# Optimization experiments

Measured on AMD Instinct MI355X. Metric: run time of the kernel, lower is better.

Reference implementation:

```python
import math
import numpy as np
import jax
import jax.numpy as jnp
from jax import lax

D_MODEL = 1024
BATCH = 2
SEQ = 8192
DEPTH = 2

NORM_EPS = 1e-6
D_FF = 2816
FFN_RES_SCALE = 0.5

REL_BUCKETS = 32
REL_MAX_DIST = 128

GDN_HEADS = 4
GDN_DK = 128
GDN_DV = 128
GDN_CONV = 4
GDN_CHUNK = 64

NSA_HEADS = 8
NSA_GROUPS = 2
NSA_DK = 96
NSA_DV = 64
CMP_LEN = 32
CMP_STRIDE = 16
CMP_HIDDEN = 256
SEL_LEN = 64
SEL_TOPK = 16
WINDOW = 512
Q_BLOCK = 128

GLA_HEADS = 4
GLA_DK = 64
GLA_DV = 128
GLA_RANK = 16
GLA_TAU = 16
GLA_CHUNK = 16

N_BRANCH = 3
MASK_VALUE = -1e30

IN_COLUMNS = (
    ('gdn_q', GDN_HEADS * GDN_DK),
    ('gdn_k', GDN_HEADS * GDN_DK),
    ('gdn_v', GDN_HEADS * GDN_DV),
    ('gdn_z', GDN_HEADS * GDN_DV),
    ('gdn_b', GDN_HEADS),
    ('gdn_a', GDN_HEADS),
    ('nsa_q', NSA_HEADS * NSA_DK),
    ('nsa_kv_cmp', NSA_GROUPS * (NSA_DK + NSA_DV)),
    ('nsa_kv_sel', NSA_GROUPS * (NSA_DK + NSA_DV)),
    ('nsa_kv_win', NSA_GROUPS * (NSA_DK + NSA_DV)),
    ('nsa_gate', 3 * NSA_HEADS),
    ('gla_q', GLA_HEADS * GLA_DK),
    ('gla_k', GLA_HEADS * GLA_DK),
    ('gla_v', GLA_HEADS * GLA_DV),
    ('gla_r', GLA_HEADS * GLA_DV),
    ('gla_a', GLA_RANK),
    ('merge_gate', N_BRANCH * D_MODEL),
)
D_IN = sum(width for _, width in IN_COLUMNS)


def rms_norm(x, w, eps=NORM_EPS):
    xf = x.astype(jnp.float32)
    y = xf * lax.rsqrt(jnp.mean(xf * xf, axis=-1, keepdims=True) + eps)
    return (y * w.astype(jnp.float32)).astype(x.dtype)


def l2_normalize(t, eps=1e-6):
    t = t.astype(jnp.float32)
    return t * lax.rsqrt(jnp.sum(t * t, axis=-1, keepdims=True) + eps)


def swiglu(h, w_gate_up, w_down):
    g, u = jnp.split(h @ w_gate_up, 2, axis=-1)
    return (jax.nn.silu(g) * u) @ w_down


def macaron_ffn(x, norm_pre, w_gate_up, w_down, norm_post):
    y = swiglu(rms_norm(x, norm_pre), w_gate_up, w_down)
    return x + FFN_RES_SCALE * rms_norm(y, norm_post)


def split_columns(p):
    out = {}
    off = 0
    for name, width in IN_COLUMNS:
        out[name] = p[..., off:off + width]
        off += width
    return out


def rel_bucket(dist):
    n = jnp.maximum(dist, 0)
    max_exact = REL_BUCKETS // 2
    nf = jnp.maximum(n, 1).astype(jnp.float32)
    large = max_exact + (jnp.log(nf / max_exact) / math.log(REL_MAX_DIST / max_exact)
                         * (REL_BUCKETS - max_exact)).astype(jnp.int32)
    large = jnp.minimum(large, REL_BUCKETS - 1)
    return jnp.where(n < max_exact, n, large)


def causal_depthwise_conv(x, w):
    k_width, ch = w.shape
    return lax.conv_general_dilated(
        x, w[:, None, :].astype(x.dtype), window_strides=(1,),
        padding=[(k_width - 1, 0)], dimension_numbers=('NWC', 'WIO', 'NWC'),
        feature_group_count=ch)


def gated_deltanet(q, k, v, z, b, a, conv_w, a_log, dt_bias, norm_w):
    B, S, _ = q.shape
    H, dk, dv, C = GDN_HEADS, GDN_DK, GDN_DV, GDN_CHUNK
    N = S // C
    f32 = jnp.float32
    qkv = jax.nn.silu(causal_depthwise_conv(jnp.concatenate([q, k, v], axis=-1), conv_w))
    q, k, v = jnp.split(qkv, [H * dk, 2 * H * dk], axis=-1)
    q = l2_normalize(q.reshape(B, S, H, dk)) * dk ** -0.5
    k = l2_normalize(k.reshape(B, S, H, dk))
    v = v.reshape(B, S, H, dv)
    beta = jax.nn.sigmoid(b.astype(f32))
    g = -jnp.exp(a_log.astype(f32)) * jax.nn.softplus(a.astype(f32) + dt_bias.astype(f32))

    def chunk(t):
        return t.reshape(B, N, C, H, -1).transpose(0, 3, 1, 2, 4).astype(f32)

    qc, kc, vc = chunk(q), chunk(k), chunk(v)
    gc = jnp.cumsum(chunk(g[..., None])[..., 0], axis=-1)
    bc = chunk(beta[..., None])[..., 0]
    lower = jnp.tril(jnp.ones((C, C), bool))
    decay = jnp.exp(jnp.where(lower, gc[..., :, None] - gc[..., None, :], -jnp.inf))
    eye = jnp.eye(C, dtype=f32)
    kb = kc * bc[..., None]
    lmat = jnp.einsum('bhnid,bhnjd->bhnij', kb, kc) * decay * (1.0 - eye)
    rhs = jnp.concatenate([vc * bc[..., None], kb * jnp.exp(gc)[..., None]], axis=-1)
    sol = lax.linalg.triangular_solve(lmat + eye, rhs, left_side=True, lower=True)
    u, w = sol[..., :dv], sol[..., dv:]
    attn = jnp.einsum('bhnid,bhnjd->bhnij', qc, kc) * decay
    q_dec = qc * jnp.exp(gc)[..., None]
    k_dec = kc * jnp.exp(gc[..., -1:] - gc)[..., None]
    c_dec = jnp.exp(gc[..., -1])

    def step(state, xs):
        attn_n, u_n, w_n, q_n, k_n, d_n = xs
        v_new = u_n - jnp.einsum('bhcd,bhde->bhce', w_n, state)
        o = jnp.einsum('bhcd,bhde->bhce', q_n, state) + jnp.einsum('bhij,bhje->bhie', attn_n, v_new)
        state = state * d_n[..., None, None] + jnp.einsum('bhcd,bhce->bhde', k_n, v_new)
        return state, o

    xs = tuple(jnp.moveaxis(t, 2, 0) for t in (attn, u, w, q_dec, k_dec, c_dec))
    _, o = lax.scan(step, jnp.zeros((B, H, dk, dv), f32), xs)
    o = jnp.moveaxis(o, 0, 2).transpose(0, 2, 3, 1, 4).reshape(B, S, H, dv)
    o = rms_norm(o, norm_w) * jax.nn.silu(z.reshape(B, S, H, dv).astype(f32))
    return o.reshape(B, S, H * dv)


def compress_blocks(t, pe, w1, w2):
    B, S, G, d = t.shape
    n_seg = S // CMP_STRIDE
    r = CMP_LEN // CMP_STRIDE
    n_cmp = n_seg - r + 1
    seg = t.reshape(B, n_seg, CMP_STRIDE, G, d)
    blocks = jnp.concatenate([seg[:, j:j + n_cmp] for j in range(r)], axis=2)
    blocks = blocks + pe[None, None, :, None, :]
    flat = blocks.transpose(0, 1, 3, 2, 4).reshape(B, n_cmp, G, CMP_LEN * d)
    return jax.nn.gelu(flat @ w1) @ w2


def native_sparse_attention(q, kv_cmp, kv_sel, kv_win, gate_logits, rel_bias,
                            pe_k, w1_k, w2_k, pe_v, w1_v, w2_v):
    B, S, _ = q.shape
    G, HPG = NSA_GROUPS, NSA_HEADS // NSA_GROUPS
    dk, dv = NSA_DK, NSA_DV
    f32 = jnp.float32
    n_q = S // Q_BLOCK
    n_cmp = (S - CMP_LEN) // CMP_STRIDE + 1
    n_sel = S // SEL_LEN
    k_top = min(SEL_TOPK, n_sel)
    scale = dk ** -0.5

    def split_kv(kv):
        kv = kv.reshape(B, S, G, dk + dv)
        return kv[..., :dk], kv[..., dk:]

    k_c, v_c = split_kv(kv_cmp)
    k_s, v_s = split_kv(kv_sel)
    k_w, v_w = split_kv(kv_win)
    k_cmp = compress_blocks(k_c, pe_k, w1_k, w2_k)
    v_cmp = compress_blocks(v_c, pe_v, w1_v, w2_v)
    k_blk = k_s.reshape(B, n_sel, SEL_LEN, G, dk).transpose(0, 3, 1, 2, 4)
    v_blk = v_s.reshape(B, n_sel, SEL_LEN, G, dv).transpose(0, 3, 1, 2, 4)
    pad = ((0, 0), (WINDOW, 0), (0, 0), (0, 0))
    k_wp, v_wp = jnp.pad(k_w, pad), jnp.pad(v_w, pad)

    cmp_end = jnp.arange(n_cmp) * CMP_STRIDE + CMP_LEN - 1
    c_start = np.arange(n_cmp) * CMP_STRIDE
    s_start = np.arange(n_sel) * SEL_LEN
    overlap = jnp.asarray(((c_start[:, None] < s_start[None, :] + SEL_LEN)
                           & (c_start[:, None] + CMP_LEN > s_start[None, :])).astype(np.float32))
    tbl = rel_bias.astype(f32)
    tbl_g = tbl.reshape(REL_BUCKETS, G, HPG).transpose(1, 0, 2)
    bi = jnp.arange(B)[:, None, None, None]
    gi = jnp.arange(G)[None, None, :, None]
    sel_ids = jnp.arange(n_sel)
    kw_off = jnp.arange(WINDOW + Q_BLOCK) - WINDOW

    def head_bias(dist):
        bias = tbl[rel_bucket(dist)]
        return bias.reshape(dist.shape[0], dist.shape[1], G, HPG).transpose(2, 3, 0, 1)

    def block(args):
        i, qb, gb = args
        q0 = i * Q_BLOCK
        t = q0 + jnp.arange(Q_BLOCK)
        dist_c = t[:, None] - cmp_end[None, :]
        valid_c = dist_c >= 0
        s_c = jnp.einsum('bghqd,bngd->bghqn', qb, k_cmp).astype(f32) * scale + head_bias(dist_c)
        p_c = jax.nn.softmax(jnp.where(valid_c, s_c, MASK_VALUE), axis=-1)
        p_c = p_c * jnp.any(valid_c, axis=-1)[:, None]
        o_c = jnp.einsum('bghqn,bngd->bqghd', p_c.astype(v_cmp.dtype), v_cmp)
        imp = jnp.einsum('bghqn,ns->bqgs', p_c, overlap)
        blk_t = (t // SEL_LEN)[:, None]
        forced = (sel_ids == 0) | (sel_ids == blk_t) | (sel_ids == blk_t - 1)
        future = sel_ids > blk_t
        imp = jnp.where(forced[:, None, :], jnp.inf, jnp.where(future[:, None, :], -jnp.inf, imp))
        _, sel = lax.top_k(imp, k_top)
        k_g = k_blk[bi, gi, sel].reshape(B, Q_BLOCK, G, k_top * SEL_LEN, dk)
        v_g = v_blk[bi, gi, sel].reshape(B, Q_BLOCK, G, k_top * SEL_LEN, dv)
        pos = (sel[..., None] * SEL_LEN + jnp.arange(SEL_LEN)).reshape(B, Q_BLOCK, G, k_top * SEL_LEN)
        dist_s = t[None, :, None, None] - pos
        bias_s = tbl_g[gi, rel_bucket(dist_s)].transpose(0, 2, 4, 1, 3)
        s_s = jnp.einsum('bghqd,bqgsd->bghqs', qb, k_g).astype(f32) * scale + bias_s
        valid_s = (dist_s >= 0).transpose(0, 2, 1, 3)[:, :, None]
        p_s = jax.nn.softmax(jnp.where(valid_s, s_s, MASK_VALUE), axis=-1)
        o_s = jnp.einsum('bghqs,bqgsd->bqghd', p_s.astype(v_g.dtype), v_g)
        k_wb = lax.dynamic_slice_in_dim(k_wp, q0, WINDOW + Q_BLOCK, axis=1)
        v_wb = lax.dynamic_slice_in_dim(v_wp, q0, WINDOW + Q_BLOCK, axis=1)
        kpos = q0 + kw_off
        dist_w = t[:, None] - kpos[None, :]
        valid_w = (dist_w >= 0) & (dist_w < WINDOW) & (kpos[None, :] >= 0)
        s_w = jnp.einsum('bghqd,bkgd->bghqk', qb, k_wb).astype(f32) * scale + head_bias(dist_w)
        p_w = jax.nn.softmax(jnp.where(valid_w, s_w, MASK_VALUE), axis=-1)
        o_w = jnp.einsum('bghqk,bkgd->bqghd', p_w.astype(v_wb.dtype), v_wb)
        gb = gb.reshape(B, Q_BLOCK, G, HPG, 3)
        o = gb[..., 0:1] * o_c + gb[..., 1:2] * o_s + gb[..., 2:3] * o_w
        return o.reshape(B, Q_BLOCK, NSA_HEADS * dv)

    qb = q.reshape(B, n_q, Q_BLOCK, G, HPG, dk).transpose(1, 0, 3, 4, 2, 5)
# ... rest of the reference not shown
```

## Files before the change

kernel.hip:

```cpp
#include <hip/hip_runtime.h>
#include <cstdio>
#include <cstdint>
#ifndef MK_ONE_LAUNCH
#define MK_ONE_LAUNCH 1
#endif
namespace pg8 {
#define PG8_LAS __attribute__((address_space(3)))
typedef unsigned short bf16_t;
typedef short bf16x8 __attribute__((ext_vector_type(8)));
typedef float f32x4 __attribute__((ext_vector_type(4)));
typedef unsigned u32x4 __attribute__((ext_vector_type(4)));
typedef unsigned u32x2 __attribute__((ext_vector_type(2)));
constexpr int BM = 256, BK = 64, HALF = 128, HTB = HALF * BK * 2  , STAGE_BYTES = 8 * HTB, NXCD = 8, WGM = 8;

__host__ __device__ __forceinline__ int lds_byte(int r, int c) { const int st = (r >> 4) * 2 + (c >> 5), rr = r & 15, cc = c & 31, ob = rr * 64 + cc * 2; return st * 1024 + (ob ^ (((ob >> 9) & 1) << 5)); }
__host__ __device__ __forceinline__ void stage_rc(int b, int& R, int& C) { const int st = b / 1024, sb = b % 1024, swz = sb ^ (((sb >> 9) & 1) << 5); R = (st >> 1) * 16 + swz / 64; C = (st & 1) * 32 + (swz % 64) / 2; }
__host__ __device__ __forceinline__ int perm32(int rho) { const int n = rho >> 4, i = rho & 15; return 8 * (i >> 2) + 4 * n + (i & 3); }

struct Unit { int pm, pn; };
struct Gemm { const bf16_t* A; const bf16_t* Bt; int M, N, K, lda, ldb; };

struct StaticOrder {
    int nM, nN, nwg, G, c;
    __host__ __device__ void init(int M, int N, int G_, int c_) { nM = M / BM; nN = N / BM; nwg = nM * nN; G = G_; c = c_; }
// ... 34 lines not shown
                asm volatile("" ::: "memory");
            }
    }
};
struct EpiGelu {
    static constexpr bool PERM = false, AFTER_DRAIN = false;
    bf16_t* Hd; const float* bias;
    __device__ __forceinline__ void operator()(const f32x4 (&acc)[2][2][4][2], const Unit& u, int wr, int wc, int fr, int fq) const {
        const int row0 = u.pm * BM + wr * 64 + fr, col0 = wc * 32 + 4 * fq;
#pragma unroll
        for (int bj = 0; bj < 2; ++bj)
#pragma unroll
            for (int n = 0; n < 2; ++n) { const int c = col0 + bj * HALF + n * 16; const f32x4 bv = *(const f32x4*)(bias + c);
#pragma unroll
                for (int ai = 0; ai < 2; ++ai)
#pragma unroll
                    for (int m = 0; m < 4; ++m) { f32x4 v = acc[ai][bj][m][n] + bv;
#pragma unroll
                        for (int i = 0; i < 4; ++i) { const float x = v[i]; const float u2 = 1.5957691216057308f * (x + 0.044715f * x * x * x); v[i] = x * (1.f - __builtin_amdgcn_rcpf(1.f + __expf(u2))); }
                        u32x2 w; w.x = cvt_pk_bf16(v[0], v[1]); w.y = cvt_pk_bf16(v[2], v[3]);
                        *(u32x2*)(Hd + (size_t)(row0 + ai * HALF + m * 16) * 256 + c) = w; asm volatile("" ::: "memory"); } }
    }
};
struct EpiF32 {
    static constexpr bool PERM = false, AFTER_DRAIN = false;
    float* Y; int ldc;
    __device__ __forceinline__ void operator()(const f32x4 (&acc)[2][2][4][2], const Unit& u, int wr, int wc, int fr, int fq) const {
        const int row0 = u.pm * BM + wr * 64 + fr, col0 = u.pn * BM + wc * 32 + 4 * fq;
#pragma unroll
        for (int ai = 0; ai < 2; ++ai)
#pragma unroll
            for (int m = 0; m < 4; ++m) { float* p = Y + (size_t)(row0 + ai * HALF + m * 16) * ldc + col0;
#pragma unroll
                for (int bj = 0; bj < 2; ++bj)
#pragma unroll
                    for (int n = 0; n < 2; ++n) *(f32x4*)(p + bj * HALF + n * 16) = acc[ai][bj][m][n]; }
    }
};
struct EpiWin {
    static constexpr bool PERM = true, AFTER_DRAIN = false;
    bf16_t* PA; float* SM; bf16_t* G; bf16_t* KCF; bf16_t* VCF;
    __device__ __forceinline__ void operator()(const f32x4 (&acc)[2][2][4][2], const Unit& u, int wr, int wc, int fr, int fq) const {
        const int row0 = u.pm * BM + wr * 64 + fr, cw = wc * 32 + 8 * fq;
        const bool gate = u.pn >= 21;
#pragma unroll
        for (int ai = 0; ai < 2; ++ai)
// ... 2 lines not shown
#pragma unroll
                for (int bj = 0; bj < 2; ++bj) {
                    f32x4 v0 = acc[ai][bj][m][0], v1 = acc[ai][bj][m][1];
                    if (gate) {
#pragma unroll
                        for (int i = 0; i < 4; ++i) { v0[i] = sigmoid_f(v0[i]); v1[i] = sigmoid_f(v1[i]); }
                    }
                    u32x4 w; w.x = cvt_pk_bf16(v0[0], v0[1]); w.y = cvt_pk_bf16(v0[2], v0[3]); w.z = cvt_pk_bf16(v1[0], v1[1]); w.w = cvt_pk_bf16(v1[2], v1[3]);
                    if (gate) *(u32x4*)(G + row * 3072 + (u.pn - 21) * BM + bj * HALF + cw) = w;
                    else {
                        const int col = u.pn * BM + bj * HALF + cw;
                        *(u32x4*)(PA + row * 5376 + col) = w;
                        if (col >= 5312) { float* s = SM + row * 64 + (col - 5312); *(f32x4*)s = v0; *(f32x4*)(s + 4) = v1; }
                        if (col >= 2816 && col < 3136) { const int off = col - 2816, gg = off >= 160, c = off - gg * 160;
                            if (c < 96) *(u32x4*)(KCF + ((size_t)gg * 8192 + row) * 96 + c) = w; else *(u32x4*)(VCF + ((size_t)gg * 8192 + row) * 64 + (c - 96)) = w; }
                    }
                    asm volatile("" ::: "memory");
                }
            }
    }
};
struct EpiMerge {
    static constexpr bool PERM = false, AFTER_DRAIN = false;
    const bf16_t* G; float* RMW; bf16_t* MG; int STEP;
    __device__ __forceinline__ void operator()(const f32x4 (&acc)[2][2][4][2], const Unit& u, int wr, int wc, int fr, int fq) const {
        const int row0 = u.pm * BM + wr * 64 + fr, col0 = u.pn * BM + wc * 32 + 4 * fq;
#pragma unroll
        for (int ai = 0; ai < 2; ++ai)
#pragma unroll
          for (int mp = 0; mp < 2; ++mp) {
            u32x2 gw[2][2][2]; f32x4 rv[2][2][2];
#pragma unroll
            for (int mi = 0; mi < 2; ++mi) { const size_t row = (size_t)(row0 + ai * HALF + (2 * mp + mi) * 16); const bf16_t* gp = G + row * 3072 + col0; const float* rp = RMW + row * 1024 + col0;
#pragma unroll
                for (int bj = 0; bj < 2; ++bj)
#pragma unroll
                    for (int n = 0; n < 2; ++n) { gw[mi][bj][n] = *(const u32x2*)(gp + bj * HALF + n * 16); if (STEP != 0) rv[mi][bj][n] = *(const f32x4*)(rp + bj * HALF + n * 16); } }
#pragma unroll
            for (int mi = 0; mi < 2; ++mi) { const int m = 2 * mp + mi; const size_t row = (size_t)(row0 + ai * HALF + m * 16);
#pragma unroll
                for (int bj = 0; bj < 2; ++bj)
#pragma unroll
                    for (int n = 0; n < 2; ++n) { const int c = col0 + bj * HALF + n * 16; const u32x2 g2 = gw[mi][bj][n];
                        f32x4 v = acc[ai][bj][m][n]; v[0] *= bflo(g2.x); v[1] *= bfhi(g2.x); v[2] *= bflo(g2.y); v[3] *= bfhi(g2.y);
                        if (STEP != 0) v = v + rv[mi][bj][n];
                        if (STEP != 2) *(f32x4*)(RMW + row * 1024 + c) = v;
                        else { u32x2 w; w.x = cvt_pk_bf16(v[0], v[1]); w.y = cvt_pk_bf16(v[2], v[3]); *(u32x2*)(MG + row * 1024 + c) = w; }
                    } }
            asm volatile("" ::: "memory");
        }
    }
};

template <class Epi, class Sched, bool ALIGN_EPI = false, bool SP2 = false>
__device__ __forceinline__ void gemm_phase(PG8_LAS unsigned char* lds, const Gemm g, const Sched& S, const Epi& E) {
    int tid_ = threadIdx.x; asm volatile("" : "+v"(tid_));
    const int tid = tid_, wid = __builtin_amdgcn_readfirstlane(tid >> 6), lane = tid & 63, wr = wid >> 2, wc = wid & 3, fr = lane & 15, fq = lane >> 4;
    const int K = g.K, nt = K / BK, lda = g.lda, ldb = g.ldb;
    unsigned voffA[2], voffB[2];
#pragma unroll
    for (int i = 0; i < 2; ++i) { int R, C; stage_rc(tid * 16 + i * 8192, R, C); const int Rb = Epi::PERM ? ((R & ~31) + perm32(R & 31)) : R;
        voffA[i] = (unsigned)(R * lda + C) * 2u; voffB[i] = (unsigned)(Rb * ldb + C) * 2u; }
    const size_t kstep = (size_t)(BK * 2);
    const size_t hstepA = (size_t)HALF * lda * 2, tstepA = 2 * hstepA;
    const size_t hstep = (size_t)HALF * ldb * 2;
    const size_t tstep = 2 * hstep;
    const unsigned ldsw = (unsigned)wid * 1024u;
    const int aoff = lds_byte(wr * 64 + fr, fq * 8), boff = lds_byte(wc * 32 + fr, fq * 8);
#define PG8_SA(b, h) (((b) * 2 + (h)) * HTB)
#define PG8_SB(b, h) ((4 + (b) * 2 + (h)) * HTB)
// ... 216 lines not shown
    const bool okc = (n0 + (lane & 31)) < N;
#pragma unroll 8
    for (int i = 0; i < 32; ++i) { const int kk = 2 * i + (lane >> 5); scr[kk * 33 + (lane & 31)] = okc ? W[(size_t)(k0 + kk) * N + n0 + (lane & 31)] : 0.f; }
    LDS_WAIT(); asm volatile("" ::: "memory");
    const int c = lane & 7;
#pragma unroll
    for (int j = 0; j < 4; ++j) { const int n = (lane >> 3) + 8 * j; const LAS float* s = scr + (8 * c) * 33 + n;
        v4u o; o.x = pk2(s[0 * 33], s[1 * 33]); o.y = pk2(s[2 * 33], s[3 * 33]); o.z = pk2(s[4 * 33], s[5 * 33]); o.w = pk2(s[6 * 33], s[7 * 33]);
        if (n0 + n < N) *(v4u*)(WT + (size_t)rm(n0 + n) * K + k0 + 8 * c) = o; }
    LDS_WAIT(); asm volatile("" ::: "memory");
}
struct MapId { __device__ __forceinline__ int operator()(int n) const { return n; } };
struct MapGU { __device__ __forceinline__ int operator()(int n) const { const int u = n >= DFF, j = u ? n - DFF : n; return 256 * (j >> 7) + 128 * u + (j & 127); } };
struct MapWin { __device__ __forceinline__ int operator()(int c) const {
    if (c < 2048) return c;
    if (c < 2056) return PA_SM + (c - 2048);
    if (c < 2824) return PA_NQ + (c - 2056);
    if (c < 3784) return PA_KC + (c - 2824);
    if (c < 3808) return PA_SM + 8 + (c - 3784);
    if (c < 5344) return PA_LQ + (c - 3808);
    if (c < 5360) return PA_SM + 32 + (c - 5344);
    return NPA + (c - 5360); } };

__device__ __forceinline__ void row_pass(const float* xin, const float* y, const float* wpost, float scale, float* xout, const float* wnext, bf16* xn, int lane) {
    f32x4 v[4];
#pragma unroll
    for (int j = 0; j < 4; ++j) v[j] = ((const f32x4*)xin)[lane + 64 * j];
    if (y) {
        f32x4 yv[4]; float s = 0.f;
#pragma unroll
        for (int j = 0; j < 4; ++j) { yv[j] = ((const f32x4*)y)[lane + 64 * j]; s += (yv[j].x * yv[j].x + yv[j].y * yv[j].y) + (yv[j].z * yv[j].z + yv[j].w * yv[j].w); }
        const float r = scale / sqrtf(wave_sum(s) * (1.f / DM) + NORM_EPS);
#pragma unroll
        for (int j = 0; j < 4; ++j) { const f32x4 w = ((const f32x4*)wpost)[lane + 64 * j]; v[j] = v[j] + yv[j] * w * r; }
    }
    if (xout) {
#pragma unroll
        for (int j = 0; j < 4; ++j) ((f32x4*)xout)[lane + 64 * j] = v[j];
    }
    if (xn) {
        float s = 0.f;
#pragma unroll
        for (int j = 0; j < 4; ++j) s += (v[j].x * v[j].x + v[j].y * v[j].y) + (v[j].z * v[j].z + v[j].w * v[j].w);
        const float r = 1.f / sqrtf(wave_sum(s) * (1.f / DM) + NORM_EPS);
#pragma unroll
        for (int j = 0; j < 4; ++j) { const f32x4 w = ((const f32x4*)wnext)[lane + 64 * j]; const f32x4 o = v[j] * w * r;
            v2u pk; pk.x = pk2(o.x, o.y); pk.y = pk2(o.z, o.w); ((v2u*)xn)[lane + 64 * j] = pk; }
    }
}

__device__ __forceinline__ void gdn_out_item(const float* ORAW, const bf16* PA, const float* nw, bf16* OA, int t, int h, int lane) {
    const float o0 = ORAW[(size_t)t * 512 + h * 128 + 2 * lane], o1 = ORAW[(size_t)t * 512 + h * 128 + 2 * lane + 1];
    const float rr = 1.f / sqrtf(wave_sum(o0 * o0 + o1 * o1) * (1.f / 128.f) + NORM_EPS);
    const unsigned z = *(const unsigned*)(PA + (size_t)t * NPA + PA_GZ + h * 128 + 2 * lane);
// ... 535 lines not shown
        if (T < ntile) nsa_cmp_tile(kb, u, T, ncv, t, t0, head, qf, relb, btab, sv, lane);
#pragma unroll
        for (int r = 0; r < 4; ++r) pt[u][r] = (sv[r] > -1.0e29f) ? __builtin_amdgcn_exp2f(sv[r] - c.M) * c.inv : 0.f;
        const float x3 = pt[u][3];
        float prev = __shfl(x3, (lane + 48) & 63);
        const float nxt = __shfl(x3, 48 + fr);
        if (q == 0) prev = c.carry;
        c.carry = nxt;
        float v = ((pt[u][0] + pt[u][1]) + (pt[u][2] + pt[u][3])) + prev;
        v += __shfl_xor(v, 1); v += __shfl_xor(v, 2);
        if (hh == 0 && T < ntile) imp[tl * 128 + 4 * T + q] = v;
    }
    const bf16x8 pb = pack_ctiles(pt[0], pt[1]);
    v2u va[4][2];
#pragma unroll
    for (int dt = 0; dt < 4; ++dt) { const unsigned char* vp = kb + 64 * 208 + (16 * dt + fr) * 80 + q * 8; va[dt][0] = *(const v2u*)(vp); va[dt][1] = *(const v2u*)(vp + 32); }
    __builtin_amdgcn_sched_barrier(0);
#pragma unroll
    for (int dt = 0; dt < 4; ++dt) { v4u w0; w0.x = va[dt][0].x; w0.y = va[dt][0].y; w0.z = va[dt][1].x; w0.w = va[dt][1].y;
        oc[dt] = MFMA16(__builtin_bit_cast(bf16x8, w0), pb, oc[dt]); }
}
__device__ __forceinline__ void nsa_unit(const bf16* PA, const float* SM, const bf16* KCH, const bf16* KCL, const bf16* VCT, const bf16* VTS, const bf16* VTW,
                                         const LAS float* relb, const LAS int* btab, bf16* OB, int T0, int g, unsigned char* lds, int tid, int abl) {
    const int lane = tid & 63, wave = __builtin_amdgcn_readfirstlane(tid >> 6), q = lane >> 4, fr = lane & 15, tl = fr >> 2, hh = fr & 3;
    const int t0 = T0 + 4 * wave, t = t0 + tl, head = g * 4 + hh;
    v4u sgA[3] = {}, sgB[3] = {};
    bf16x8 qf[3];
#pragma unroll
    for (int kk = 0; kk < 3; ++kk) qf[kk] = *(const bf16x8*)(PA + (size_t)t * NPA + PA_NQ + head * 96 + 32 * kk + q * 8);
    float* imp = (float*)(lds + NSA_WOFF + wave * 2048);
    __syncthreads();
#pragma unroll
    for (int i = 0; i < 8; ++i) imp[lane + 64 * i] = 0.f;
    const int ncv = t >= 31 ? (t - 31) / 16 + 1 : 0;
    const int ncvw = (t0 + 3) >= 31 ? (t0 + 3 - 31) / 16 + 1 : 0;
    const int ncvu = (T0 + 31) >= 31 ? (T0 + 31 - 31) / 16 + 1 : 0;
    const int ntile = (ncvw + 15) >> 4, npair = (ncvu + 31) >> 5;
    f32x4 oc[4];
#pragma unroll
    for (int dt = 0; dt < 4; ++dt) oc[dt] = (f32x4){0.f, 0.f, 0.f, 0.f};
    if (npair > 0) {
        NsaCmp c; c.m = NSA_MASK; c.l = 0.f; c.M = 0.f; c.inv = 0.f; c.carry = 0.f;
#define F_C(i, sg) NSA_FETCH_C((i), sg)
#define P_C(b, sg) NSA_PUT_C((b), sg)
#define C_P1(i, b) if (!(abl & 4)) nsa_cmp_pass1(lds + (b) * NSA_BUF, (i), ntile, ncv, t, t0, head, qf, relb, btab, c, lane)
        NSA_PIPELINE(npair, F_C, P_C, C_P1);
// ... 77 lines not shown
#pragma unroll
    for (int dt = 0; dt < 4; ++dt) { const f32x4 o = oc[dt] * gc + os[dt] * gs + ow[dt] * gw;
        v2u w; w.x = pk2(o[0], o[1]); w.y = pk2(o[2], o[3]);
        *(v2u*)(OB + (size_t)t * 512 + head * 64 + 16 * dt + 4 * q) = w; }
    asm volatile("" ::: "memory");
}
__device__ __forceinline__ void nsa_vt_item(const bf16* PA, bf16* VTS, bf16* VTW, int item, unsigned short* wl, int lane) {
    const int chunk = item >> 2, g = (item >> 1) & 1, which = item & 1;
    const int kcol = which ? PA_KW : PA_KS; bf16* VT = which ? VTW : VTS;
    for (int i = 0; i < 8; ++i) { const int tt = i * 8 + (lane >> 3), c8 = lane & 7;
        const v4u x = *(const v4u*)(PA + (size_t)(chunk * 64 + tt) * NPA + kcol + g * 160 + 96 + c8 * 8);
        unsigned* d = (unsigned*)(wl + tt * 66 + c8 * 8); d[0] = x.x; d[1] = x.y; d[2] = x.z; d[3] = x.w; }
    LDS_WAIT(); asm volatile("" ::: "memory");
    for (int i = 0; i < 8; ++i) { const int dv = i * 8 + (lane >> 3), c8 = lane & 7;
        unsigned short e[8];
#pragma unroll
        for (int j = 0; j < 8; ++j) e[j] = wl[(c8 * 8 + j) * 66 + dv];
        v4u w; w.x = e[0] | ((unsigned)e[1] << 16); w.y = e[2] | ((unsigned)e[3] << 16); w.z = e[4] | ((unsigned)e[5] << 16); w.w = e[6] | ((unsigned)e[7] << 16);
        *(v4u*)(VT + (size_t)(g * 64 + dv) * SEQ + chunk * 64 + c8 * 8) = w; }
    LDS_WAIT(); asm volatile("" ::: "memory");
}

constexpr size_t CMP_KCF = 0, CMP_VCF = 3328 * 1024, CMP_H1K = 5632 * 1024, CMP_H1V = 6144 * 1024;
constexpr size_t CW_W1K = 0, CW_W1V = 1536 * 1024, CW_BPART = 2560 * 1024, CW_BIAS = CW_BPART + 2 * 16 * 256 * 4;
constexpr size_t CMP_PART = 8 * 1024 * 1024;
template <int ND>
__device__ __forceinline__ void cmp_layer2(const float* hrow, const float* w2, int nd_total, float (&acc)[ND]) {
#pragma unroll
    for (int i = 0; i < ND; ++i) acc[i] = 0.f;
#pragma unroll 4
    for (int j = 0; j < 256; ++j) {
        const float hv = hrow[j];
        const f32x4* wp = (const f32x4*)(w2 + (size_t)j * nd_total);
#pragma unroll
        for (int i4 = 0; i4 < ND / 4; ++i4) { const f32x4 wv = wp[i4]; acc[4 * i4] += hv * wv.x; acc[4 * i4 + 1] += hv * wv.y; acc[4 * i4 + 2] += hv * wv.z; acc[4 * i4 + 3] += hv * wv.w; }
    }
}

constexpr int PH_PER_LAYER = 22, NPHASES = DEPTH * PH_PER_LAYER;
#ifndef PROBE_ABL
#define PROBE_ABL 0
#endif
enum { K_CONV = 0, K_F1, K_GF32, K_ROWS, K_M1, K_M2, K_M3, K_M4, K_M5, K_M2B };
constexpr size_t ALPHA_OFF = 276 * MiB;
static_assert(ALPHA_OFF + GLA_BYTES <= 290 * MiB && WS_WGU + GLA_VBYTES <= WS_WD && WS_QKV + GDN_BYTES <= WS_KCMP, "gla/gdn images");
__global__ void __launch_bounds__(NTHR, 2) mk_fwd(Args args) {
    extern __shared__ __attribute__((aligned(16))) unsigned char lds[];
// ... 28 lines not shown
            bf16* WGU = (bf16*)(ws + WS_WGU); bf16* WD = (bf16*)(ws + WS_WD); bf16* WIN = (bf16*)(ws + WS_WIN); bf16* WB = (bf16*)(ws + WS_WB); bf16* WO = (bf16*)(ws + WS_WO);
            LAS float* scr = (LAS float*)(ldsl + wave * 16384);
            const float* w_gu = args.in[sub ? I_F2GU : I_F1GU] + (size_t)l * DM * 2 * DFF;
            const float* w_dn = args.in[sub ? I_F2D : I_F1D] + (size_t)l * DFF * DM;
            constexpr int I_GU = (DM / 64) * (2 * DFF / 32), I_DN = (DFF / 64) * (DM / 32), I_IN = (DM / 64) * ((DIN_SRC + 31) / 32), I_BR = (512 / 64) * (DM / 32), I_OUT = (DM / 64) * (DM / 32);
            const int nitems = I_GU + I_DN + (sub == 0 ? I_IN + 3 * I_BR + I_OUT : 0);
            for (int it = gw; it < nitems; it += NGW) {
                int r = it;
                if (r < I_GU) { transpose_item(w_gu, DM, 2 * DFF, WGU, scr, r, lane, MapGU()); continue; } r -= I_GU;
                if (r < I_DN) { transpose_item(w_dn, DFF, DM, WD, scr, r, lane, MapId()); continue; } r -= I_DN;
                if (r < I_IN) { transpose_item(args.in[I_WIN] + (size_t)l * DM * DIN_SRC, DM, DIN_SRC, WIN, scr, r, lane, MapWin()); continue; } r -= I_IN;
                if (r < 3 * I_BR) { const int br = r / I_BR; transpose_item(args.in[I_WBG + br] + (size_t)l * 512 * DM, 512, DM, WB + (size_t)br * 512 * 1024, scr, r % I_BR, lane, MapId()); continue; } r -= 3 * I_BR;
                transpose_item(args.in[I_WOUT] + (size_t)l * DM * DM, DM, DM, WO, scr, r, lane, MapId());
            }
            if (sub == 0) { for (int i = gw * 64 + lane; i < 16 * DM / 2; i += NGW * 64) ((unsigned*)(WIN + (size_t)(PA_SM + 48) * DM))[i] = 0u; }
            if (l == 0 && sub == 0) { const float* n_pre = args.in[I_F1PRE]; bf16* XN = (bf16*)(ws + WS_XN);
                for (int m = gw; m < MTOK; m += NGW) row_pass(args.in[I_X] + (size_t)m * DM, nullptr, nullptr, 0.f, nullptr, n_pre, XN + (size_t)m * DM, lane); }
        } break;
        case K_F1: {
            pg8::Gemm g{(const bf16*)(ws + WS_XN), (const bf16*)(ws + WS_WGU), MTOK, 2 * DFF, DM, DM, DM}; pg8::StaticOrder S; S.init(MTOK, 2 * DFF, G, bx); pg8::EpiSwiglu E{(bf16*)(ws + WS_H), DFF};
            pg8::gemm_phase<pg8::EpiSwiglu, pg8::StaticOrder, true, true>(ldsl, g, S, E);
        } break;
        case K_GF32: {
            pg8::Gemm g; pg8::EpiF32 E; pg8::StaticOrder S;
            if (mixer) { g = pg8::Gemm{(const bf16*)(ws + WS_MG), (const bf16*)(ws + WS_WO), SEQ, DM, DM, DM, DM}; E = pg8::EpiF32{(float*)(ws + WS_YB), DM}; S.init(SEQ, DM, G, bx); }
            else { g = pg8::Gemm{(const bf16*)(ws + WS_H), (const bf16*)(ws + WS_WD), MTOK, DM, DFF, DFF, DFF}; E = pg8::EpiF32{(float*)(ws + WS_Y), DM}; S.init(MTOK, DM, G, bx); }
            pg8::gemm_phase<pg8::EpiF32, pg8::StaticOrder, true, true>(ldsl, g, S, E);
        } break;
        case K_ROWS: {
            float* xres = args.out; bf16* XN = (bf16*)(ws + WS_XN);
            if (mixer) {
                const float* YB = (const float*)(ws + WS_YB);
                for (int m = gw; m < SEQ; m += NGW) { const size_t r = (size_t)b * SEQ + m;
                    row_pass(xres + r * DM, YB + (size_t)m * DM, args.in[I_MPOST] + l * DM, 1.0f, xres + r * DM, args.in[I_F2PRE] + l * DM, XN + r * DM, lane); }
            } else {
                const float* Y = (const float*)(ws + WS_Y);
                const float* n_post = args.in[sub ? I_F2POST : I_F1POST] + l * DM;
                const float* xin = (l == 0 && sub == 0) ? args.in[I_X] : xres;
                const float* wnext = sub == 0 ? args.in[I_MPRE] + l * DM : (l + 1 < DEPTH ? args.in[I_F1PRE] + (l + 1) * DM : nullptr);
                for (int m = gw; m < MTOK; m += NGW) row_pass(xin + (size_t)m * DM, Y + (size_t)m * DM, n_post, 0.5f, xres + (size_t)m * DM, wnext, wnext ? XN + (size_t)m * DM : nullptr, lane);
                if (sub == 0) {
                    LAS float* scr = (LAS float*)(ldsl + wave * 16384);
                    const float* w1k = args.in[I_W1K] + (size_t)l * 3072 * 256; const float* w1v = args.in[I_W1V] + (size_t)l * 2048 * 256;
                    for (int it = gw; it < 48 * 8 + 32 * 8; it += NGW) {
                        if (it < 384) transpose_item(w1k, 3072, 256, (bf16*)(ws + WS_WD + CW_W1K), scr, it, lane, MapId());
                        else transpose_item(w1v, 2048, 256, (bf16*)(ws + WS_WD + CW_W1V), scr, it - 384, lane, MapId()); }
                    if (bx < 32) { const int which = bx >> 4, part = bx & 15, j = tid & 255, hf = tid >> 8;
                        const int per = which ? 128 : 192, i0 = part * per + hf * (per / 2);
                        const float* pe = which ? args.in[I_PEV] + l * 32 * 64 : args.in[I_PEK] + l * 32 * 96; const float* w1 = which ? w1v : w1k;
                        float a = 0.f;
                        for (int i = i0; i < i0 + per / 2; ++i) a += pe[i] * w1[(size_t)i * 256 + j];
                        float* red = (float*)lds; __syncthreads(); red[tid] = a; __syncthreads();
                        if (tid < 256) ((float*)(ws + WS_WD + CW_BPART))[(which * 16 + part) * 256 + tid] = red[tid] + red[tid + 256];
                    }
                }
            }
        } break;
        case K_M1: {
            pg8::Gemm g{(const bf16*)(ws + WS_XN) + (size_t)b * SEQ * DM, (const bf16*)(ws + WS_WIN), SEQ, NIN, DM, DM, DM}; pg8::StaticOrder S; S.init(SEQ, NIN, G, bx);
            pg8::EpiWin E{(bf16*)(ws + WS_A), (float*)(ws + WS_SM), (bf16*)(ws + WS_G), (bf16*)(ws + WS_O + CMP_KCF), (bf16*)(ws + WS_O + CMP_VCF)};
            if (bx == 1) { bf16* KCF = (bf16*)(ws + WS_O + CMP_KCF); bf16* VCF = (bf16*)(ws + WS_O + CMP_VCF);
                for (int i = tid; i < 768; i += NTHR) ((unsigned*)(KCF + (size_t)2 * SEQ * 96))[i] = 0u; for (int i = tid; i < 512; i += NTHR) ((unsigned*)(VCF + (size_t)2 * SEQ * 64))[i] = 0u; }
            pg8::gemm_phase<pg8::EpiWin, pg8::StaticOrder, true, true>(ldsl, g, S, E);
        } break;
        case K_M2: {
            const bf16* PA = (const bf16*)(ws + WS_A); const float* SM = (const float*)(ws + WS_SM);
            if (bx == 0) { const int which = tid >> 8, j = tid & 255; float a = 0.f; const float* bp = (const float*)(ws + WS_WD + CW_BPART) + which * 16 * 256 + j;
                for (int p = 0; p < 16; ++p) a += bp[p * 256];
                ((float*)(ws + WS_WD + CW_BIAS))[which * 256 + j] = a; }
            if (bx < 32) {
                const int kv = bx >> 4, pm = (bx >> 2) & 3, ks = bx & 3;
                pg8::Gemm g = kv ? pg8::Gemm{(const bf16*)(ws + WS_O + CMP_VCF) + ks * 512, (const bf16*)(ws + WS_WD + CW_W1V) + ks * 512, 1024, 256, 512, 1024, 2048}
                                 : pg8::Gemm{(const bf16*)(ws + WS_O + CMP_KCF) + ks * 768, (const bf16*)(ws + WS_WD + CW_W1K) + ks * 768, 1024, 256, 768, 1536, 3072};
                pg8::OneTile S{pm, 0}; pg8::EpiF32 E{(float*)(ws + WS_O + CMP_PART) + ((size_t)kv * 4 + ks) * 1024 * 256, 256};
                pg8::gemm_phase<pg8::EpiF32, pg8::OneTile, false, true>(ldsl, g, S, E);
                __syncthreads();
            }
            for (int it = gw; it < NCHUNK * 4; it += NGW) nsa_vt_item(PA, (bf16*)(ws + WS_VTS), (bf16*)(ws + WS_VTW), it, (unsigned short*)(lds + wave * 16384), lane);
            for (int it = bx; it < NCHUNK * 4; it += G)
                gla_prep_item(PA, SM, args.in[I_GGW] + l * 16 * 256, args.in[I_GGB] + l * 256, ws + ALPHA_OFF, ws + WS_WGU, it >> 2, it & 3, (float*)lds, tid);
        } break;
        case K_M2B: {
            if (bx < 32) {
                const int kv = bx >> 4, rg = bx & 15;
                float* Hs = (float*)lds;
                const float* part = (const float*)(ws + WS_O + CMP_PART) + (size_t)kv * 4 * 1024 * 256; const float* bias = (const float*)(ws + WS_WD + CW_BIAS) + kv * 256;
                __syncthreads();
                for (int i = tid; i < 64 * 64; i += NTHR) { const int r = i >> 6, c4 = (i & 63) * 4; const size_t o = (size_t)(rg * 64 + r) * 256 + c4;
                    f32x4 v = *(const f32x4*)(part + o) + *(const f32x4*)(part + 262144 + o) + *(const f32x4*)(part + 2 * 262144 + o) + *(const f32x4*)(part + 3 * 262144 + o) + *(const f32x4*)(bias + c4);
#pragma unroll
                    for (int e = 0; e < 4; ++e) v[e] = gelu_tanhf_(v[e]);
                    *(f32x4*)(Hs + r * 260 + c4) = v; }
                __syncthreads();
                const int r = tid >> 3, dg = tid & 7, row = rg * 64 + r, gg = row >> 9, n = row & 511;
                if (kv == 0) { float acc[12]; cmp_layer2<12>(Hs + r * 260, args.in[I_W2K] + l * 256 * 96 + dg * 12, 96, acc);
                    if (n < 511) { bf16* KCH = (bf16*)(ws + WS_KCMP) + (size_t)(n * 2 + gg) * 96 + dg * 12; bf16* KCL = (bf16*)(ws + WS_KCL) + (size_t)(n * 2 + gg) * 96 + dg * 12;
#pragma unroll
                        for (int i = 0; i < 12; ++i) { const unsigned hi = f2bf(acc[i]); KCH[i] = (bf16)hi; KCL[i] = (bf16)f2bf(acc[i] - __uint_as_float(hi << 16)); } } }
                else { float acc[8]; cmp_layer2<8>(Hs + r * 260, args.in[I_W2V] + l * 256 * 64 + dg * 8, 64, acc);
                    if (n < 511) { bf16* VCT = (bf16*)(ws + WS_VCT) + (size_t)(gg * 64 + dg * 8) * 512 + n;
#pragma unroll
                        for (int i = 0; i < 8; ++i) VCT[(size_t)i * 512] = (bf16)f2bf(acc[i]); } }
                if (bx == 0) { if (tid < 192) { ((bf16*)(ws + WS_KCMP))[511 * 192 + tid] = 0; ((bf16*)(ws + WS_KCL))[511 * 192 + tid] = 0; } if (tid < 128) ((bf16*)(ws + WS_VCT))[tid * 512 + 511] = 0; }
            } else {
                const bf16* PA = (const bf16*)(ws + WS_A); const float* SM = (const float*)(ws + WS_SM);
                for (int it = bx - 32; it < NCHUNK * 4; it += G - 32)
                    gdn_prep_chunk(PA, SM, args.in[I_CONVW] + l * 4 * 1536, args.in[I_ALOG] + l * 4, args.in[I_DTB] + l * 4, ws + WS_QKV, it >> 2, it & 3, lds, tid);
            }
        } break;
        case K_M3: {
            const bf16* PA = (const bf16*)(ws + WS_A); bf16* OB3 = (bf16*)(ws + WS_O);
            float* wl = (float*)(lds + wave * 16384);
            if (bx < 4) { if (pmode == 0 || pmode == 1) gdn_scan_block(ws + WS_QKV, OB3, bx, lds, tid); }
            else if (bx < 8) { if (pmode == 0 || pmode == 2) gla_scan_block(ws + ALPHA_OFF, ws + WS_WGU, OB3 + 2 * (size_t)SEQ * 512, bx - 4, lds, tid); }
            else if (pmode == 0 || pmode == 3) { const LAS int* btab = (const LAS int*)(ldsl + BTAB_OFF); const LAS float* relb = (const LAS float*)(ldsl + RELB_OFF);
                unsigned* qctr = (unsigned*)(ws + WS_CTL) + CW_Q + 64 * (l * 2 + b + 4 * pmode);
                volatile unsigned* qw = (volatile unsigned*)(lds + NSA_UOFF + 256);
                for (;;) {
                    __syncthreads();
                    if (tid == 0) *qw = __hip_atomic_fetch_add(qctr, 1u, __ATOMIC_RELAXED, __HIP_MEMORY_SCOPE_AGENT);
                    __syncthreads();
                    const unsigned u = *qw;
                    if (u >= (unsigned)(SEQ / 32 * 2)) break;
                    nsa_unit(PA, (const float*)(ws + WS_SM), (const bf16*)(ws + WS_KCMP), (const bf16*)(ws + WS_KCL), (const bf16*)(ws + WS_VCT), (const bf16*)(ws + WS_VTS), (const bf16*)(ws + WS_VTW),
                             relb, btab, pmode == 3 ? (bf16*)(ws + WS_QKV) : OB3 + (size_t)SEQ * 512, SEQ - 32 - 32 * (int)(u >> 1), (int)(u & 1), lds, tid, pmode == 3 ? PROBE_ABL : 0);
                } }
        } break;
        case K_M4: {
            for (int it = gw; it < SEQ * 4; it += NGW) out_norm_item((bf16*)(ws + WS_O), (const bf16*)(ws + WS_A), PA_GZ, args.in[I_GDNNW] + l * 128, it >> 2, it & 3, lane);
            for (int it = gw; it < SEQ * 4; it += NGW) out_norm_item((bf16*)(ws + WS_O) + 2 * (size_t)SEQ * 512, (const bf16*)(ws + WS_A), PA_LR, args.in[I_GLANW] + l * 128, it >> 2, it & 3, lane);
        } break;
        case K_M5: {
#pragma unroll 1
            for (int br = 0; br < 3; ++br) {
                pg8::StaticOrder S; S.init(SEQ, DM, G, bx);
                pg8::Gemm g{(const bf16*)(ws + WS_O) + (size_t)br * SEQ * 512, (const bf16*)(ws + WS_WB) + (size_t)br * 512 * 1024, SEQ, DM, 512, 512, 512};
                pg8::EpiMerge E{(const bf16*)(ws + WS_G) + br * 1024, (float*)(ws + WS_RMW), (bf16*)(ws + WS_MG), br};
                pg8::gemm_phase<pg8::EpiMerge, pg8::StaticOrder, true, true>(ldsl, g, S, E);
            }
        } break;
        default: break;
        }
#if MK_ONE_LAUNCH
        if (pc + 1 < args.ph_hi) xcd_barrier(bar);
#endif
#undef args
    }
}

extern "C" void kernel_launch(void* const* d_in, const int* in_sizes, int n_in, void* d_out, int out_size, void* d_ws, size_t ws_size, hipStream_t stream) {
    static int grid = 0;
    if (grid == 0) {
        if (n_in != 30 || out_size != MTOK * DM || ws_size < 292 * MiB) { fprintf(stderr, "kernel_launch: unexpected shapes (n_in %d out %d ws %zu)\n", n_in, out_size, ws_size); grid = -1; return; }
        int dev = 0, cus = 0, per_cu = 0;
        if (hipGetDevice(&dev) != hipSuccess || hipDeviceGetAttribute(&cus, hipDeviceAttributeMultiprocessorCount, dev) != hipSuccess) { grid = -1; return; }
        if (hipFuncSetAttribute((const void*)mk_fwd, hipFuncAttributeMaxDynamicSharedMemorySize, LDS_BYTES) != hipSuccess) { fprintf(stderr, "kernel_launch: hipFuncSetAttribute failed\n"); grid = -1; return; }
        if (hipOccupancyMaxActiveBlocksPerMultiprocessor(&per_cu, (const void*)mk_fwd, NTHR, LDS_BYTES) != hipSuccess || per_cu < 1) { fprintf(stderr, "kernel_launch: occupancy query says %d blocks per CU\n", per_cu); grid = -1; (void)hipGetLastError(); return; }
        (void)hipGetLastError();
        grid = cus;
    }
// ... 28 lines not shown
```

Baseline: 4.719 ms.

## Store GEMM outputs and merge accumulators in bf16, MFMA compression layer-2

Output-projection and FFN down-projection results now go to workspace as bf16 instead of fp32, and the branch-merge running sum is kept in bf16. Both cut the memory traffic of those epilogues and of the following row pass. The compression MLP second layer now runs as bf16 MFMA tiles from LDS, using pre-transposed W2 weights. The blocks that do this work also join the GDN prep loop. The cost is extra rounding error on the residual updates and on the merged mixer output.

```diff
diff --git a/kernel.hip b/kernel.hip
--- a/kernel.hip
+++ b/kernel.hip
@@ -80,6 +80,21 @@
                         *(u32x2*)(Hd + (size_t)(row0 + ai * HALF + m * 16) * 256 + c) = w; asm volatile("" ::: "memory"); } }
     }
 };
+struct EpiY16 {
+    static constexpr bool PERM = true, AFTER_DRAIN = false;
+    bf16_t* Y; int ldc;
+    __device__ __forceinline__ void operator()(const f32x4 (&acc)[2][2][4][2], const Unit& u, int wr, int wc, int fr, int fq) const {
+        const int row0 = u.pm * BM + wr * 64 + fr, col0 = u.pn * BM + wc * 32 + 8 * fq;
+#pragma unroll
+        for (int ai = 0; ai < 2; ++ai)
+#pragma unroll
+            for (int m = 0; m < 4; ++m) { bf16_t* p = Y + (size_t)(row0 + ai * HALF + m * 16) * ldc + col0;
+#pragma unroll
+                for (int bj = 0; bj < 2; ++bj) { const f32x4 v0 = acc[ai][bj][m][0], v1 = acc[ai][bj][m][1];
+                    u32x4 w; w.x = cvt_pk_bf16(v0[0], v0[1]); w.y = cvt_pk_bf16(v0[2], v0[3]); w.z = cvt_pk_bf16(v1[0], v1[1]); w.w = cvt_pk_bf16(v1[2], v1[3]);
+                    *(u32x4*)(p + bj * HALF) = w; } }
+    }
+};
 struct EpiF32 {
     static constexpr bool PERM = false, AFTER_DRAIN = false;
     float* Y; int ldc;
@@ -128,30 +143,30 @@
 };
 struct EpiMerge {
     static constexpr bool PERM = false, AFTER_DRAIN = false;
-    const bf16_t* G; float* RMW; bf16_t* MG; int STEP;
+    const bf16_t* G; bf16_t* RMW; bf16_t* MG; int STEP;
     __device__ __forceinline__ void operator()(const f32x4 (&acc)[2][2][4][2], const Unit& u, int wr, int wc, int fr, int fq) const {
         const int row0 = u.pm * BM + wr * 64 + fr, col0 = u.pn * BM + wc * 32 + 4 * fq;
+        bf16_t* dst = STEP == 2 ? MG : RMW;
 #pragma unroll
         for (int ai = 0; ai < 2; ++ai)
 #pragma unroll
           for (int mp = 0; mp < 2; ++mp) {
-            u32x2 gw[2][2][2]; f32x4 rv[2][2][2];
-#pragma unroll
-            for (int mi = 0; mi < 2; ++mi) { const size_t row = (size_t)(row0 + ai * HALF + (2 * mp + mi) * 16); const bf16_t* gp = G + row * 3072 + col0; const float* rp = RMW + row * 1024 + col0;
+            u32x2 gw[2][2][2], rv[2][2][2];
+#pragma unroll
+            for (int mi = 0; mi < 2; ++mi) { const size_t row = (size_t)(row0 + ai * HALF + (2 * mp + mi) * 16); const bf16_t* gp = G + row * 3072 + col0; const bf16_t* rp = RMW + row * 1024 + col0;
 #pragma unroll
                 for (int bj = 0; bj < 2; ++bj)
 #pragma unroll
-                    for (int n = 0; n < 2; ++n) { gw[mi][bj][n] = *(const u32x2*)(gp + bj * HALF + n * 16); if (STEP != 0) rv[mi][bj][n] = *(const f32x4*)(rp + bj * HALF + n * 16); } }
-#pragma unroll
-            for (int mi = 0; mi < 2; ++mi) { const int m = 2 * mp + mi; const size_t row = (size_t)(row0 + ai * HALF + m * 16);
+                    for (int n = 0; n < 2; ++n) { gw[mi][bj][n] = *(const u32x2*)(gp + bj * HALF + n * 16); if (STEP != 0) rv[mi][bj][n] = *(const u32x2*)(rp + bj * HALF + n * 16); } }
+#pragma unroll
+            for (int mi = 0; mi < 2; ++mi) { const size_t row = (size_t)(row0 + ai * HALF + (2 * mp + mi) * 16);
 #pragma unroll
                 for (int bj = 0; bj < 2; ++bj)
 #pragma unroll
                     for (int n = 0; n < 2; ++n) { const int c = col0 + bj * HALF + n * 16; const u32x2 g2 = gw[mi][bj][n];
-                        f32x4 v = acc[ai][bj][m][n]; v[0] *= bflo(g2.x); v[1] *= bfhi(g2.x); v[2] *= bflo(g2.y); v[3] *= bfhi(g2.y);
-                        if (STEP != 0) v = v + rv[mi][bj][n];
-                        if (STEP != 2) *(f32x4*)(RMW + row * 1024 + c) = v;
-                        else { u32x2 w; w.x = cvt_pk_bf16(v[0], v[1]); w.y = cvt_pk_bf16(v[2], v[3]); *(u32x2*)(MG + row * 1024 + c) = w; }
+                        f32x4 v = acc[ai][bj][2 * mp + mi][n]; v[0] *= bflo(g2.x); v[1] *= bfhi(g2.x); v[2] *= bflo(g2.y); v[3] *= bfhi(g2.y);
+                        if (STEP != 0) { const u32x2 r2 = rv[mi][bj][n]; v[0] += bflo(r2.x); v[1] += bfhi(r2.x); v[2] += bflo(r2.y); v[3] += bfhi(r2.y); }
+                        u32x2 w; w.x = cvt_pk_bf16(v[0], v[1]); w.y = cvt_pk_bf16(v[2], v[3]); *(u32x2*)(dst + row * 1024 + c) = w;
                     } }
             asm volatile("" ::: "memory");
         }
@@ -414,14 +429,14 @@
     if (c < 5360) return PA_SM + 32 + (c - 5344);
     return NPA + (c - 5360); } };
 
-__device__ __forceinline__ void row_pass(const float* xin, const float* y, const float* wpost, float scale, float* xout, const float* wnext, bf16* xn, int lane) {
+__device__ __forceinline__ void row_pass(const float* xin, const bf16* y, const float* wpost, float scale, float* xout, const float* wnext, bf16* xn, int lane) {
     f32x4 v[4];
 #pragma unroll
     for (int j = 0; j < 4; ++j) v[j] = ((const f32x4*)xin)[lane + 64 * j];
     if (y) {
         f32x4 yv[4]; float s = 0.f;
 #pragma unroll
-        for (int j = 0; j < 4; ++j) { yv[j] = ((const f32x4*)y)[lane + 64 * j]; s += (yv[j].x * yv[j].x + yv[j].y * yv[j].y) + (yv[j].z * yv[j].z + yv[j].w * yv[j].w); }
+        for (int j = 0; j < 4; ++j) { const v2u yw = ((const v2u*)y)[lane + 64 * j]; yv[j] = (f32x4){bflo(yw.x), bfhi(yw.x), bflo(yw.y), bfhi(yw.y)}; s += (yv[j].x * yv[j].x + yv[j].y * yv[j].y) + (yv[j].z * yv[j].z + yv[j].w * yv[j].w); }
         const float r = scale / sqrtf(wave_sum(s) * (1.f / DM) + NORM_EPS);
 #pragma unroll
         for (int j = 0; j < 4; ++j) { const f32x4 w = ((const f32x4*)wpost)[lane + 64 * j]; v[j] = v[j] + yv[j] * w * r; }
@@ -1003,6 +1018,7 @@
 }
 __device__ __forceinline__ void nsa_unit(const bf16* PA, const float* SM, const bf16* KCH, const bf16* KCL, const bf16* VCT, const bf16* VTS, const bf16* VTW,
                                          const LAS float* relb, const LAS int* btab, bf16* OB, int T0, int g, unsigned char* lds, int tid, int abl) {
+    asm volatile("" : "+v"(tid));
     const int lane = tid & 63, wave = __builtin_amdgcn_readfirstlane(tid >> 6), q = lane >> 4, fr = lane & 15, tl = fr >> 2, hh = fr & 3;
     const int t0 = T0 + 4 * wave, t = t0 + tl, head = g * 4 + hh;
     v4u sgA[3] = {}, sgB[3] = {};
@@ -1126,7 +1142,7 @@
 }
 
 constexpr size_t CMP_KCF = 0, CMP_VCF = 3328 * 1024, CMP_H1K = 5632 * 1024, CMP_H1V = 6144 * 1024;
-constexpr size_t CW_W1K = 0, CW_W1V = 1536 * 1024, CW_BPART = 2560 * 1024, CW_BIAS = CW_BPART + 2 * 16 * 256 * 4;
+constexpr size_t CW_W1K = 0, CW_W1V = 1536 * 1024, CW_BPART = 2560 * 1024, CW_BIAS = CW_BPART + 2 * 16 * 256 * 4, CW_W2K = 2688 * 1024, CW_W2V = CW_W2K + 96 * 256 * 2;
 constexpr size_t CMP_PART = 8 * 1024 * 1024;
 template <int ND>
 __device__ __forceinline__ void cmp_layer2(const float* hrow, const float* w2, int nd_total, float (&acc)[ND]) {
@@ -1201,19 +1217,19 @@
             pg8::gemm_phase<pg8::EpiSwiglu, pg8::StaticOrder, true, true>(ldsl, g, S, E);
         } break;
         case K_GF32: {
-            pg8::Gemm g; pg8::EpiF32 E; pg8::StaticOrder S;
-            if (mixer) { g = pg8::Gemm{(const bf16*)(ws + WS_MG), (const bf16*)(ws + WS_WO), SEQ, DM, DM, DM, DM}; E = pg8::EpiF32{(float*)(ws + WS_YB), DM}; S.init(SEQ, DM, G, bx); }
-            else { g = pg8::Gemm{(const bf16*)(ws + WS_H), (const bf16*)(ws + WS_WD), MTOK, DM, DFF, DFF, DFF}; E = pg8::EpiF32{(float*)(ws + WS_Y), DM}; S.init(MTOK, DM, G, bx); }
-            pg8::gemm_phase<pg8::EpiF32, pg8::StaticOrder, true, true>(ldsl, g, S, E);
+            pg8::Gemm g; pg8::EpiY16 E; pg8::StaticOrder S;
+            if (mixer) { g = pg8::Gemm{(const bf16*)(ws + WS_MG), (const bf16*)(ws + WS_WO), SEQ, DM, DM, DM, DM}; E = pg8::EpiY16{(bf16*)(ws + WS_YB), DM}; S.init(SEQ, DM, G, bx); }
+            else { g = pg8::Gemm{(const bf16*)(ws + WS_H), (const bf16*)(ws + WS_WD), MTOK, DM, DFF, DFF, DFF}; E = pg8::EpiY16{(bf16*)(ws + WS_Y), DM}; S.init(MTOK, DM, G, bx); }
+            pg8::gemm_phase<pg8::EpiY16, pg8::StaticOrder, true, true>(ldsl, g, S, E);
         } break;
         case K_ROWS: {
             float* xres = args.out; bf16* XN = (bf16*)(ws + WS_XN);
             if (mixer) {
-                const float* YB = (const float*)(ws + WS_YB);
+                const bf16* YB = (const bf16*)(ws + WS_YB);
                 for (int m = gw; m < SEQ; m += NGW) { const size_t r = (size_t)b * SEQ + m;
                     row_pass(xres + r * DM, YB + (size_t)m * DM, args.in[I_MPOST] + l * DM, 1.0f, xres + r * DM, args.in[I_F2PRE] + l * DM, XN + r * DM, lane); }
             } else {
-                const float* Y = (const float*)(ws + WS_Y);
+                const bf16* Y = (const bf16*)(ws + WS_Y);
                 const float* n_post = args.in[sub ? I_F2POST : I_F1POST] + l * DM;
                 const float* xin = (l == 0 && sub == 0) ? args.in[I_X] : xres;
                 const float* wnext = sub == 0 ? args.in[I_MPRE] + l * DM : (l + 1 < DEPTH ? args.in[I_F1PRE] + (l + 1) * DM : nullptr);
@@ -1221,9 +1237,11 @@
                 if (sub == 0) {
                     LAS float* scr = (LAS float*)(ldsl + wave * 16384);
                     const float* w1k = args.in[I_W1K] + (size_t)l * 3072 * 256; const float* w1v = args.in[I_W1V] + (size_t)l * 2048 * 256;
-                    for (int it = gw; it < 48 * 8 + 32 * 8; it += NGW) {
+                    for (int it = gw; it < 48 * 8 + 32 * 8 + 12 + 8; it += NGW) {
                         if (it < 384) transpose_item(w1k, 3072, 256, (bf16*)(ws + WS_WD + CW_W1K), scr, it, lane, MapId());
-                        else transpose_item(w1v, 2048, 256, (bf16*)(ws + WS_WD + CW_W1V), scr, it - 384, lane, MapId()); }
+                        else if (it < 640) transpose_item(w1v, 2048, 256, (bf16*)(ws + WS_WD + CW_W1V), scr, it - 384, lane, MapId());
+                        else if (it < 652) transpose_item(args.in[I_W2K] + l * 256 * 96, 256, 96, (bf16*)(ws + WS_WD + CW_W2K), scr, it - 640, lane, MapId());
+                        else transpose_item(args.in[I_W2V] + l * 256 * 64, 256, 64, (bf16*)(ws + WS_WD + CW_W2V), scr, it - 652, lane, MapId()); }
                     if (bx < 32) { const int which = bx >> 4, part = bx & 15, j = tid & 255, hf = tid >> 8;
                         const int per = which ? 128 : 192, i0 = part * per + hf * (per / 2);
                         const float* pe = which ? args.in[I_PEV] + l * 32 * 64 : args.in[I_PEK] + l * 32 * 96; const float* w1 = which ? w1v : w1k;
@@ -1262,28 +1280,38 @@
         case K_M2B: {
             if (bx < 32) {
                 const int kv = bx >> 4, rg = bx & 15;
-                float* Hs = (float*)lds;
+                bf16* Hs = (bf16*)lds;
                 const float* part = (const float*)(ws + WS_O + CMP_PART) + (size_t)kv * 4 * 1024 * 256; const float* bias = (const float*)(ws + WS_WD + CW_BIAS) + kv * 256;
                 __syncthreads();
                 for (int i = tid; i < 64 * 64; i += NTHR) { const int r = i >> 6, c4 = (i & 63) * 4; const size_t o = (size_t)(rg * 64 + r) * 256 + c4;
                     f32x4 v = *(const f32x4*)(part + o) + *(const f32x4*)(part + 262144 + o) + *(const f32x4*)(part + 2 * 262144 + o) + *(const f32x4*)(part + 3 * 262144 + o) + *(const f32x4*)(bias + c4);
 #pragma unroll
                     for (int e = 0; e < 4; ++e) v[e] = gelu_tanhf_(v[e]);
-                    *(f32x4*)(Hs + r * 260 + c4) = v; }
+                    v2u w; w.x = pk2(v[0], v[1]); w.y = pk2(v[2], v[3]); *(v2u*)(Hs + r * 264 + c4) = w; }
                 __syncthreads();
-                const int r = tid >> 3, dg = tid & 7, row = rg * 64 + r, gg = row >> 9, n = row & 511;
-                if (kv == 0) { float acc[12]; cmp_layer2<12>(Hs + r * 260, args.in[I_W2K] + l * 256 * 96 + dg * 12, 96, acc);
-                    if (n < 511) { bf16* KCH = (bf16*)(ws + WS_KCMP) + (size_t)(n * 2 + gg) * 96 + dg * 12; bf16* KCL = (bf16*)(ws + WS_KCL) + (size_t)(n * 2 + gg) * 96 + dg * 12;
-#pragma unroll
-                        for (int i = 0; i < 12; ++i) { const unsigned hi = f2bf(acc[i]); KCH[i] = (bf16)hi; KCL[i] = (bf16)f2bf(acc[i] - __uint_as_float(hi << 16)); } } }
-                else { float acc[8]; cmp_layer2<8>(Hs + r * 260, args.in[I_W2V] + l * 256 * 64 + dg * 8, 64, acc);
-                    if (n < 511) { bf16* VCT = (bf16*)(ws + WS_VCT) + (size_t)(gg * 64 + dg * 8) * 512 + n;
-#pragma unroll
-                        for (int i = 0; i < 8; ++i) VCT[(size_t)i * 512] = (bf16)f2bf(acc[i]); } }
+                {
+                    const int q = lane >> 4, fr = lane & 15, rt = wave & 3, nct = kv ? 2 : 3;
+                    const bf16* w2t = (const bf16*)(ws + WS_WD + (kv ? CW_W2V : CW_W2K));
+                    bf16x8 af[8];
+#pragma unroll
+                    for (int kk = 0; kk < 8; ++kk) af[kk] = *(const bf16x8*)(Hs + (16 * rt + fr) * 264 + 32 * kk + 8 * q);
+#pragma unroll 1
+                    for (int ci = 0; ci < nct; ++ci) { const int ct = (wave >> 2) * nct + ci;
+                        f32x4 acc = {0.f, 0.f, 0.f, 0.f};
+#pragma unroll
+                        for (int kk = 0; kk < 8; ++kk) acc = MFMA16(af[kk], *(const bf16x8*)(w2t + (size_t)(16 * ct + fr) * 256 + 32 * kk + 8 * q), acc);
+#pragma unroll
+                        for (int r = 0; r < 4; ++r) { const int row = rg * 64 + 16 * rt + 4 * q + r, gg = row >> 9, n = row & 511, dd = 16 * ct + fr;
+                            if (n < 511) {
+                                if (kv == 0) { const unsigned hi = f2bf(acc[r]); ((bf16*)(ws + WS_KCMP))[(size_t)(n * 2 + gg) * 96 + dd] = (bf16)hi; ((bf16*)(ws + WS_KCL))[(size_t)(n * 2 + gg) * 96 + dd] = (bf16)f2bf(acc[r] - __uint_as_float(hi << 16)); }
+                                else ((bf16*)(ws + WS_VCT))[(size_t)(gg * 64 + dd) * 512 + n] = (bf16)f2bf(acc[r]); } }
+                    }
+                }
                 if (bx == 0) { if (tid < 192) { ((bf16*)(ws + WS_KCMP))[511 * 192 + tid] = 0; ((bf16*)(ws + WS_KCL))[511 * 192 + tid] = 0; } if (tid < 128) ((bf16*)(ws + WS_VCT))[tid * 512 + 511] = 0; }
-            } else {
+            }
+            {
                 const bf16* PA = (const bf16*)(ws + WS_A); const float* SM = (const float*)(ws + WS_SM);
-                for (int it = bx - 32; it < NCHUNK * 4; it += G - 32)
+                for (int it = bx; it < NCHUNK * 4; it += G)
                     gdn_prep_chunk(PA, SM, args.in[I_CONVW] + l * 4 * 1536, args.in[I_ALOG] + l * 4, args.in[I_DTB] + l * 4, ws + WS_QKV, it >> 2, it & 3, lds, tid);
             }
         } break;
@@ -1314,7 +1342,7 @@
             for (int br = 0; br < 3; ++br) {
                 pg8::StaticOrder S; S.init(SEQ, DM, G, bx);
                 pg8::Gemm g{(const bf16*)(ws + WS_O) + (size_t)br * SEQ * 512, (const bf16*)(ws + WS_WB) + (size_t)br * 512 * 1024, SEQ, DM, 512, 512, 512};
-                pg8::EpiMerge E{(const bf16*)(ws + WS_G) + br * 1024, (float*)(ws + WS_RMW), (bf16*)(ws + WS_MG), br};
+                pg8::EpiMerge E{(const bf16*)(ws + WS_G) + br * 1024, (bf16*)(ws + WS_RMW), (bf16*)(ws + WS_MG), br};
                 pg8::gemm_phase<pg8::EpiMerge, pg8::StaticOrder, true, true>(ldsl, g, S, E);
             }
         } break;
```

Result: faster. 4.568 ms (-3.2%).
